# Kernel optimization log

Measured on AMD Instinct MI355X. Metric: run time of the kernel, lower is better.

## Reference

```python
import jax
import jax.numpy as jnp
from jax import lax
import numpy as np

D_MODEL = 1024
BATCH = 2
SEQ = 8192
DEPTH = 4

GRID_W = 64
CTX_LEN = 256
EPS = 1e-6

POOL_WIDTH = 512
POOL_WINDOWS = (2, 4, 8, 16)
POOL_GROUP = POOL_WIDTH // len(POOL_WINDOWS)

HY_WIDTH = 512
HY_EMB = 33
HY_BANDS = (HY_EMB - 1) // 2
HY_FILTER_HIDDEN = 64

MLA_HEADS = 8
QK_NOPE = 64
QK_ROPE = 32
QK_DIM = QK_NOPE + QK_ROPE
V_HEAD = 64
Q_LORA = 384
KV_LORA = 256
MLA_SCALE = QK_DIM ** -0.5
ROPE_BASE = 10000.0
Q_BLOCK = 128

D_FF = 4 * D_MODEL
N_BRANCH = 3
N_MOD = 6

OFF_POOL = 0
OFF_HY = OFF_POOL + POOL_WIDTH
OFF_Q = OFF_HY + 3 * HY_WIDTH
OFF_KV = OFF_Q + Q_LORA
OFF_GATE = OFF_KV + KV_LORA + QK_ROPE
D_IN = OFF_GATE + N_BRANCH * D_MODEL


def rmsnorm(x, g):
    xf = x.astype(jnp.float32)
    y = xf * lax.rsqrt(jnp.mean(xf * xf, axis=-1, keepdims=True) + EPS)
    return (y * g.astype(jnp.float32)).astype(x.dtype)


def axial_rope_tables(n_rows):
    f32 = jnp.float32
    rows = jnp.repeat(jnp.arange(n_rows, dtype=f32), GRID_W)
    cols = jnp.tile(jnp.arange(GRID_W, dtype=f32), n_rows)
    half = QK_ROPE // 2
    inv = ROPE_BASE ** (-jnp.arange(0, half, 2, dtype=f32) / half)
    ar = rows[:, None] * inv
    ac = cols[:, None] * inv
    ang = jnp.concatenate([ar, ar, ac, ac], axis=-1)
    return jnp.cos(ang), jnp.sin(ang)


def apply_axial_rope(x, cos, sin):
    q = QK_ROPE // 4
    rot = jnp.concatenate([-x[..., q:2 * q], x[..., :q], -x[..., 3 * q:], x[..., 2 * q:3 * q]], axis=-1)
    return x * cos.astype(x.dtype) + rot * sin.astype(x.dtype)


def pool_mixer(p, w_group, scale):
    f32 = jnp.float32
    b_, L, _ = p.shape
    pf = p.astype(f32)
    cs = jnp.concatenate([jnp.zeros((b_, 1, POOL_WIDTH), f32), jnp.cumsum(pf, axis=1)], axis=1)
    t = jnp.arange(L)
    outs = []
    for gi, w in enumerate(POOL_WINDOWS):
        lo = jnp.clip(t - w // 2, 0, L)
        hi = jnp.clip(t + w // 2, 0, L)
        sl = slice(gi * POOL_GROUP, (gi + 1) * POOL_GROUP)
        csg = cs[:, :, sl]
        mean = (jnp.take(csg, hi, axis=1) - jnp.take(csg, lo, axis=1)) / (hi - lo).astype(f32)[None, :, None]
        outs.append(mean - pf[:, :, sl])
    u = jnp.stack(outs, axis=2).astype(p.dtype)
    u = jnp.einsum('blgc,gcd->blgd', u, w_group).reshape(b_, L, POOL_WIDTH)
    return u * scale


def short_conv(u, w, b):
    up = jnp.pad(u, ((0, 0), (1, 1), (0, 0)))
    return up[:, :-2] * w[0] + up[:, 1:-1] * w[1] + up[:, 2:] * w[2] + b


def hyena_filter(L, w1, b1, freq1, w2, b2, freq2, w3, decay):
    f32 = jnp.float32
    t = jnp.linspace(0.0, 1.0, L, dtype=f32)[:, None]
    omega = 2.0 * np.pi * jnp.arange(L, dtype=f32)[:, None] / L
    bands = jnp.linspace(1e-4, HY_BANDS - 1, HY_BANDS, dtype=f32)[None, :]
    z = jnp.concatenate([t, jnp.cos(omega * bands), -jnp.sin(omega * bands)], axis=-1)
    hid = jnp.sin(freq1.astype(f32) * (z @ w1.astype(f32) + b1.astype(f32)))
    hid = jnp.sin(freq2.astype(f32) * (hid @ w2.astype(f32) + b2.astype(f32)))
    h = (hid @ w3.astype(f32)).reshape(L, 2, HY_WIDTH)
    h = h * jnp.exp(-t[:, :, None] * jnp.abs(decay.astype(f32)))
    h_fwd, h_bwd = h[:, 0], h[1:, 1]
    l1 = jnp.sum(jnp.abs(h_fwd), axis=0) + jnp.sum(jnp.abs(h_bwd), axis=0)
    filt = jnp.concatenate([h_fwd, jnp.zeros((1, HY_WIDTH), f32), h_bwd[::-1]], axis=0)
    return filt / l1


def long_conv(u, filt):
    L = u.shape[1]
    u_f = jnp.fft.rfft(u.astype(jnp.float32), n=2 * L, axis=1)
    f_f = jnp.fft.rfft(filt, n=2 * L, axis=0)
    y = jnp.fft.irfft(u_f * f_f[None], n=2 * L, axis=1)[:, :L]
    return y.astype(u.dtype)


def hyena_mixer(u, lp):
    L = u.shape[1]
    x0, x1, v = jnp.split(short_conv(u, lp['hy_conv_w'], lp['hy_conv_b']), 3, axis=-1)
    filt = hyena_filter(L, lp['hy_f_w1'], lp['hy_f_b1'], lp['hy_f_freq1'], lp['hy_f_w2'],
                        lp['hy_f_b2'], lp['hy_f_freq2'], lp['hy_f_w3'], lp['hy_decay'])
    zv = v * x1
    return x0 * (long_conv(zv, filt) + zv * lp['hy_bias'])


def mla_query(c_q, q_norm_g, w_uq, cos, sin):
    b_, L, _ = c_q.shape
    q = (rmsnorm(c_q, q_norm_g) @ w_uq).reshape(b_, L, MLA_HEADS, QK_DIM)
    if cos is None:
        return q
    q_pe = apply_axial_rope(q[..., QK_NOPE:], cos[None, :, None, :], sin[None, :, None, :])
    return jnp.concatenate([q[..., :QK_NOPE], q_pe], axis=-1)


def mla_kv(c_kv, kv_norm_g, w_ukv, cos, sin):
    b_, L, _ = c_kv.shape
    kv = (rmsnorm(c_kv[..., :KV_LORA], kv_norm_g) @ w_ukv).reshape(b_, L, MLA_HEADS, QK_NOPE + V_HEAD)
    k_nope, v = kv[..., :QK_NOPE], kv[..., QK_NOPE:]
    k_pe = c_kv[..., KV_LORA:]
    if cos is not None:
        k_pe = apply_axial_rope(k_pe, cos[None], sin[None])
    k_pe = jnp.broadcast_to(k_pe[:, :, None, :], (b_, L, MLA_HEADS, QK_ROPE))
    return jnp.concatenate([k_nope, k_pe], axis=-1), v


def attend(q, k, v):
    s = jnp.einsum('bqhd,bkhd->bhqk', q, k).astype(jnp.float32) * MLA_SCALE
    p = jax.nn.softmax(s, axis=-1).astype(v.dtype)
    return jnp.einsum('bhqk,bkhd->bqhd', p, v)


def blocked_attend(q, k, v):
    b_, L, H, dk = q.shape
    qb = q.reshape(b_, L // Q_BLOCK, Q_BLOCK, H, dk).transpose(1, 0, 2, 3, 4)
    ob = lax.map(lambda qi: attend(qi, k, v), qb)
    return ob.transpose(1, 0, 2, 3, 4).reshape(b_, L, H, V_HEAD)


def token_mix(proj, k_ctx, v_ctx, lp, cos, sin):
    b_, L, _ = proj.shape
    ga, gb, gc = jnp.split(jax.nn.sigmoid(proj[..., OFF_GATE:]), N_BRANCH, axis=-1)
    a = pool_mixer(proj[..., OFF_POOL:OFF_HY], lp['pool_w'], lp['pool_scale']) @ lp['pool_out']
    b = hyena_mixer(proj[..., OFF_HY:OFF_Q], lp) @ lp['hy_out']
    q = mla_query(proj[..., OFF_Q:OFF_KV], lp['q_norm_g'], lp['w_uq'], cos, sin)
    if cos is None:
        o = attend(q, k_ctx, v_ctx)
    else:
        k_lat, v_lat = mla_kv(proj[..., OFF_KV:OFF_GATE], lp['kv_norm_g'], lp['w_ukv'], cos, sin)
        o = blocked_attend(q, jnp.concatenate([k_ctx, k_lat], axis=1), jnp.concatenate([v_ctx, v_lat], axis=1))
    cm = o.reshape(b_, L, MLA_HEADS * V_HEAD) @ lp['w_o']
    return (ga * a + gb * b + gc * cm) @ lp['w_out']


def sq_relu_mlp(x, w1, w2):
    return jnp.square(jax.nn.relu(x @ w1)) @ w2


def setup_inputs(seed: int = 0) -> dict:
    key = jax.random.key(seed)
    ks = iter(jax.random.split(key, 40))
    f32 = jnp.float32

    def nrm(shape, s):
        return jax.random.normal(next(ks), shape, f32) * s

    def gain(shape):
        return 1.0 + nrm(shape, 0.02)

    L_ = DEPTH
    return {
        'x': nrm((BATCH, SEQ, D_MODEL), 1.0),
        'c': nrm((BATCH, D_MODEL), 1.0),
        'ctx': nrm((BATCH, CTX_LEN, D_MODEL), 1.0),
        'c_ctx': nrm((D_MODEL,), 1.0),
        'w_mod': nrm((L_, D_MODEL, N_MOD * D_MODEL), 0.5 * D_MODEL ** -0.5),
        'b_mod': nrm((L_, N_MOD * D_MODEL), 0.02),
        'norm1_g': gain((L_, D_MODEL)),
        'norm2_g': gain((L_, D_MODEL)),
        'w_in': nrm((L_, D_MODEL, D_IN), D_MODEL ** -0.5),
        'pool_w': nrm((L_, len(POOL_WINDOWS), POOL_GROUP, POOL_GROUP), POOL_GROUP ** -0.5),
        'pool_scale': 1.0 + nrm((L_, POOL_WIDTH), 0.1),
        'pool_out': nrm((L_, POOL_WIDTH, D_MODEL), POOL_WIDTH ** -0.5),
        'hy_conv_w': nrm((L_, 3, 3 * HY_WIDTH), 3 ** -0.5),
        'hy_conv_b': nrm((L_, 3 * HY_WIDTH), 0.02),
        'hy_f_w1': nrm((L_, HY_EMB, HY_FILTER_HIDDEN), HY_EMB ** -0.5),
        'hy_f_b1': nrm((L_, HY_FILTER_HIDDEN), 0.1),
        'hy_f_freq1': 1.0 + nrm((L_, HY_FILTER_HIDDEN), 0.1),
        'hy_f_w2': nrm((L_, HY_FILTER_HIDDEN, HY_FILTER_HIDDEN), HY_FILTER_HIDDEN ** -0.5),
        'hy_f_b2': nrm((L_, HY_FILTER_HIDDEN), 0.1),
        'hy_f_freq2': 1.0 + nrm((L_, HY_FILTER_HIDDEN), 0.1),
        'hy_f_w3': nrm((L_, HY_FILTER_HIDDEN, 2 * HY_WIDTH), HY_FILTER_HIDDEN ** -0.5),
        'hy_decay': jax.random.uniform(next(ks), (L_, 2, HY_WIDTH), f32, 3.0, 15.0),
        'hy_bias': nrm((L_, HY_WIDTH), 0.5),
        'hy_out': nrm((L_, HY_WIDTH, D_MODEL), HY_WIDTH ** -0.5),
        'q_norm_g': gain((L_, Q_LORA)),
        'w_uq': nrm((L_, Q_LORA, MLA_HEADS * QK_DIM), Q_LORA ** -0.5),
        'kv_norm_g': gain((L_, KV_LORA)),
        'w_ukv': nrm((L_, KV_LORA, MLA_HEADS * (QK_NOPE + V_HEAD)), KV_LORA ** -0.5),
        'w_o': nrm((L_, MLA_HEADS * V_HEAD, D_MODEL), (MLA_HEADS * V_HEAD) ** -0.5),
        'w_out': nrm((L_, D_MODEL, D_MODEL), D_MODEL ** -0.5),
        'w_ff1': nrm((L_, D_MODEL, D_FF), D_MODEL ** -0.5),
        'w_ff2': nrm((L_, D_FF, D_MODEL), D_FF ** -0.5),
        'final_g': gain((D_MODEL,)),
    }


def reference(x, c, ctx, c_ctx, w_mod, b_mod, norm1_g, norm2_g, w_in, pool_w, pool_scale, pool_out,
              hy_conv_w, hy_conv_b, hy_f_w1, hy_f_b1, hy_f_freq1, hy_f_w2, hy_f_b2, hy_f_freq2, hy_f_w3,
              hy_decay, hy_bias, hy_out, q_norm_g, w_uq, kv_norm_g, w_ukv, w_o, w_out, w_ff1, w_ff2,
              final_g):
    ROWS = x.shape[1] // GRID_W
    cos, sin = axial_rope_tables(ROWS)
    s_lat = jax.nn.silu(c)
    s_ctx = jax.nn.silu(c_ctx)
    h, hc = x, ctx
    for l in range(DEPTH):
        lp = {
            'pool_w': pool_w[l], 'pool_scale': pool_scale[l], 'pool_out': pool_out[l],
            'hy_conv_w': hy_conv_w[l], 'hy_conv_b': hy_conv_b[l],
            'hy_f_w1': hy_f_w1[l], 'hy_f_b1': hy_f_b1[l], 'hy_f_freq1': hy_f_freq1[l],
            'hy_f_w2': hy_f_w2[l], 'hy_f_b2': hy_f_b2[l], 'hy_f_freq2': hy_f_freq2[l],
            'hy_f_w3': hy_f_w3[l], 'hy_decay': hy_decay[l], 'hy_bias': hy_bias[l], 'hy_out': hy_out[l],
            'q_norm_g': q_norm_g[l], 'w_uq': w_uq[l], 'kv_norm_g': kv_norm_g[l], 'w_ukv': w_ukv[l],
            'w_o': w_o[l], 'w_out': w_out[l],
        }
        last = l == DEPTH - 1
        sh1, sc1, g1, sh2, sc2, g2 = jnp.split((s_lat @ w_mod[l] + b_mod[l])[:, None, :], N_MOD, axis=-1)
        mod_c = s_ctx @ w_mod[l] + b_mod[l]
        sh1c, sc1c = mod_c[:D_MODEL], mod_c[D_MODEL:2 * D_MODEL]
        xn = rmsnorm(h, norm1_g[l]) * (1 + sc1) + sh1
        xnc = rmsnorm(hc, norm1_g[l]) * (1 + sc1c) + sh1c
        if last:
            proj_c = None
            ckv_c = xnc @ w_in[l][:, OFF_KV:OFF_GATE]
# ... rest of the reference not shown
```

## Files before the change

kernel.hip:

```cpp
#include <hip/hip_runtime.h>
#include <hip/hip_cooperative_groups.h>
#include <cstdio>
namespace cg = cooperative_groups;

typedef unsigned short u16;
using bf16x8 = __attribute__((ext_vector_type(8))) short;
using f32x4 = __attribute__((ext_vector_type(4))) float;
using f32x16 = __attribute__((ext_vector_type(16))) float;

constexpr int D = 1024, SEQ = 8192, CTX = 256, SP = 8448, MROWS = 16896, NMT = 66;
constexpr int DIN = 5792, DINP = 5888, DFF = 4096;
constexpr int OFF_HY = 512, OFF_Q = 2048, OFF_KV = 2432, OFF_GATE = 2720;
constexpr int NT = 512;
constexpr float EPS = 1e-6f;

constexpr size_t WS_H = 0;
constexpr size_t WS_PROJ = WS_H + (size_t)MROWS * D * 4;
constexpr size_t WS_U = WS_PROJ + (size_t)MROWS * DINP * 2;
constexpr size_t WS_Y = WS_U + (size_t)MROWS * 512 * 2;
constexpr size_t WS_O = WS_Y + (size_t)MROWS * 512 * 2;
constexpr size_t WS_Q = WS_O + (size_t)MROWS * 512 * 2;
constexpr size_t WS_K = WS_Q + (size_t)16 * SP * 96 * 2;
constexpr size_t WS_VT = WS_K + (size_t)16 * SP * 96 * 2;
constexpr size_t WS_ZV = WS_VT + (size_t)16 * 64 * SP * 2;
constexpr size_t WS_HID2 = WS_ZV + (size_t)512 * SP * 8;
constexpr size_t WS_HID2C = WS_HID2 + (size_t)4 * 8192 * 64 * 4;
constexpr size_t WS_MOD = WS_HID2C + (size_t)4 * 256 * 64 * 4;
constexpr size_t WS_ROPE = WS_MOD + (size_t)4 * 3 * 6144 * 4;
constexpr size_t WS_TW = WS_ROPE + (size_t)128 * 8 * 8;
constexpr size_t WS_WPE = WS_TW + (size_t)16384 * 8;
constexpr size_t WS_BAR = WS_WPE + (size_t)4 * 1024 * 512 * 2;
constexpr size_t WS_END = WS_BAR + 1024;
constexpr size_t WO_IN = 0;
constexpr size_t WO_FF1 = WO_IN + (size_t)DINP * 1024 * 2;
constexpr size_t WO_FF2 = WO_FF1 + (size_t)4096 * 1024 * 2;
constexpr size_t WO_OUT = WO_FF2 + (size_t)4096 * 1024 * 2;
constexpr size_t WO_HY = WO_OUT + (size_t)1024 * 1024 * 2;
constexpr size_t WO_WO = WO_HY + (size_t)1024 * 512 * 2;
constexpr size_t WO_PE = WO_WO + (size_t)1024 * 512 * 2;
constexpr size_t WO_UQ = WO_PE + (size_t)1024 * 512 * 2;
constexpr size_t WO_UKV = WO_UQ + (size_t)768 * 384 * 2;
constexpr size_t WO_FILT = WO_UKV + (size_t)1024 * 256 * 2;
constexpr size_t WO_END = WO_FILT + (size_t)1024 * 8192 * 2;
constexpr size_t WS_W3T = WS_HID2 + (size_t)4 * 8192 * 64 * 2;

constexpr int AUX_OFF = 147456;
constexpr int LDS_BYTES = AUX_OFF + 8192;

struct Params {
  const float* in[33];
  float* out;
  char* ws;
  int ph_lo, ph_hi;
};

struct Ctx { const unsigned long long* intab; char* ws; float* out; };
__device__ __forceinline__ const float* pin(const Ctx& c, int i) {
  unsigned long long v = c.intab[i];
  unsigned lo = __builtin_amdgcn_readfirstlane((unsigned)v), hi = __builtin_amdgcn_readfirstlane((unsigned)(v >> 32));
  return (const float*)(((unsigned long long)hi << 32) | lo);
}

typedef __bf16 hwbf2 __attribute__((ext_vector_type(2)));
typedef float hwf2 __attribute__((ext_vector_type(2)));
__device__ __forceinline__ unsigned pk2(float a, float b) {
  hwf2 v = {a, b};
  hwbf2 r = __builtin_convertvector(v, hwbf2);
  return __builtin_bit_cast(unsigned, r);
}
__device__ __forceinline__ u16 f2bf(float f) { return (u16)(pk2(f, 0.f) & 0xffffu); }
__device__ __forceinline__ float bf2f(u16 b) { return __uint_as_float(((unsigned)b) << 16); }
__device__ __forceinline__ float shx(float v, int o) {
  int l = __builtin_amdgcn_mbcnt_hi(~0u, __builtin_amdgcn_mbcnt_lo(~0u, 0u));
  asm volatile("" : "+v"(l));
  return __int_as_float(__builtin_amdgcn_ds_bpermute((l ^ o) << 2, __float_as_int(v)));
}
__device__ __forceinline__ float wave_sum(float v) {
#pragma unroll
  for (int o = 1; o < 64; o <<= 1) v += shx(v, o);
  return v;
}
__device__ __forceinline__ int grp_of_row(int m) {
  int tile = m >> 8, b = tile / 33, t33 = tile - b * 33;
  return t33 == 0 ? 2 : b;
}
__device__ __forceinline__ float2 cmul(float2 a, float2 b) { return make_float2(a.x * b.x - a.y * b.y, a.x * b.y + a.y * b.x); }

__device__ __forceinline__ int tid_l() { int t = threadIdx.x; asm volatile("" : "+v"(t)); return t; }
__device__ __forceinline__ void grid_barrier(unsigned* bar, unsigned target) {
  asm volatile("s_waitcnt vmcnt(0)" ::: "memory");
  __syncthreads();
  if (threadIdx.x == 0) {
    __builtin_amdgcn_fence(__ATOMIC_RELEASE, "agent");
    asm volatile("s_waitcnt vmcnt(0)" ::: "memory");
    __hip_atomic_fetch_add(bar, 1u, __ATOMIC_RELAXED, __HIP_MEMORY_SCOPE_AGENT);
    while (__hip_atomic_load(bar, __ATOMIC_RELAXED, __HIP_MEMORY_SCOPE_AGENT) < target) __builtin_amdgcn_s_sleep(2);
    __builtin_amdgcn_fence(__ATOMIC_ACQUIRE, "agent");
    asm volatile("s_waitcnt vmcnt(0)" ::: "memory");
  }
  __syncthreads();
}
#define WAIT_V(n) asm volatile("s_waitcnt vmcnt(%0)" ::"n"(n) : "memory")
#define SCHED() __builtin_amdgcn_sched_barrier(0)
#define RAW_BARRIER() do { asm volatile("s_waitcnt lgkmcnt(0)" ::: "memory"); __builtin_amdgcn_s_barrier(); } while (0)

constexpr float QSCALE = 0.10206207261596575f * 1.4426950408889634f;
enum { EM_PROJ = 0, EM_SQRELU = 1, EM_RESID = 2, EM_RESID_AT = 3, EM_FILT = 4, EM_Q = 6, EM_KV = 7 };
struct Epi {
  int mode;
  char* ws;
  const float* gate;
  const float2* rope_lds;
  u16* filt_out;
  __device__ __forceinline__ void proj(int row, int col, f32x4 v) const {
    {
      u16* out = (u16*)(ws + WS_PROJ);
#pragma unroll
      for (int j = 0; j < 4; ++j) out[(size_t)(row + j) * DINP + col] = f2bf(v[j]);
    }
  }
  __device__ __forceinline__ void sqrelu(int row, int col, f32x4 v) const {
    {
      u16* out = (u16*)(ws + WS_PROJ);
#pragma unroll
      for (int j = 0; j < 4; ++j) { float r = fmaxf(v[j], 0.f); out[(size_t)(row + j) * DFF + col] = f2bf(r * r); }
    }
  }
  __device__ __forceinline__ void resid(int row, int col, f32x4 v) const {
    {
      float* h = (float*)(ws + WS_H);
      float g = gate[grp_of_row(row) * 6144 + col];
#pragma unroll
      for (int j = 0; j < 4; ++j) unsafeAtomicAdd(h + (size_t)(row + j) * D + col, g * v[j]);
    }
  }
  __device__ __forceinline__ void filt(int row, int col, f32x4 v) const {
    uint2 o;
    o.x = pk2(v[0], v[1]);
    o.y = pk2(v[2], v[3]);
    *(uint2*)(filt_out + (size_t)col * 8192 + row) = o;
  }
  __device__ __forceinline__ void q(int row, int col, f32x4 v) const {
    {
      u16* Q = (u16*)(ws + WS_Q);
      const float2* rope = rope_lds;
      int head = col / 96, d = col - head * 96;
      int b = row / SP, pos0 = row - b * SP;
      bool isrope = (d >= 64) && (pos0 >= CTX);
      int rd = d - 64;
#pragma unroll
      for (int j = 0; j < 4; ++j) {
        float val = v[j];
        float partner = shx(val, 8);
        int pos = pos0 + j;
        if (isrope) {
          int t = pos - CTX, idx = (rd < 16) ? (t >> 6) : (t & 63);
          float2 cs = rope[idx * 8 + (rd & 7)];
          float sgn = (rd & 8) ? 1.f : -1.f;
          val = val * cs.x + sgn * partner * cs.y;
        }
        Q[((size_t)(b * 8 + head) * SP + pos) * 96 + d] = f2bf(val * QSCALE);
      }
    }
  }
  __device__ __forceinline__ void kv(int row, int col, f32x4 v) const {
    {
      u16* Kb = (u16*)(ws + WS_K);
      u16* Vt = (u16*)(ws + WS_VT);
      int head = col >> 7, j2 = col & 127;
      int b = row / SP, pos0 = row - b * SP;
      if (j2 < 64) {
#pragma unroll
        for (int j = 0; j < 4; ++j) Kb[((size_t)(b * 8 + head) * SP + pos0 + j) * 96 + j2] = f2bf(v[j]);
      } else {
        uint2 o;
        o.x = pk2(v[0], v[1]);
        o.y = pk2(v[2], v[3]);
        *(uint2*)(Vt + ((size_t)(b * 8 + head) * 64 + (j2 - 64)) * SP + pos0) = o;
      }
    }
  }
};
struct GD { const u16* A; int lda; const u16* Bt; int ldb; int K; int nN; int mode; int ks; };

constexpr int G_TILE_B = 256 * 64 * 2, G_STAGE_B = 2 * G_TILE_B;
__device__ __forceinline__ int lds_byte(int r, int c) {
  int st = (r >> 4) * 2 + (c >> 5), ob = (r & 15) * 64 + (c & 31) * 2;
  return st * 1024 + (ob ^ (((ob >> 9) & 1) << 5));
}
__device__ __forceinline__ void stage_rc(int b, int& R, int& C) {
  int st = b >> 10, sb = b & 1023, swz = sb ^ (((sb >> 9) & 1) << 5);
  R = (st / 2) * 16 + swz / 64;
  C = (st % 2) * 32 + (swz % 64) / 2;
}

template <int MI>
__device__ __forceinline__ void gemm_core(const u16* __restrict__ A, int lda, const u16* __restrict__ Bt, int ldb, int K,
                                          int brow, int bcol, char* shm, f32x4 (&acc)[MI][4]) {
  constexpr int TILE_A = MI * 32 * 64 * 2, TILE_BB = 256 * 64 * 2, STAGE = TILE_A + TILE_BB;
  const int tid = tid_l(), wid = tid >> 6, lane = tid & 63, wr = wid >> 2, wc = wid & 3, fr = lane & 15, fq = lane >> 4;
  const u16* Ab = A + (size_t)brow * lda;
  const u16* Bb = Bt + (size_t)bcol * ldb;
  int sR[4], sC[4];
#pragma unroll
  for (int i = 0; i < 4; ++i) stage_rc(wid * 1024 + i * 8192 + lane * 16, sR[i], sC[i]);
#define SA(b) (shm + (b) * STAGE)
#define SB(b) (shm + (b) * STAGE + TILE_A)
#define GLDS_STAGE(buf, kt)                                                                                              \
  do {                                                                                                                   \
    _Pragma("unroll") for (int i = 0; i < 4; ++i) {                                                                      \
      if (i < MI / 2)                                                                                                    \
        __builtin_amdgcn_global_load_lds((const unsigned*)(Ab + (size_t)sR[i] * lda + (kt) * 64 + sC[i]),                \
                                         (unsigned*)(SA(buf) + wid * 1024 + i * 8192), 16, 0, 0);                        \
      __builtin_amdgcn_global_load_lds((const unsigned*)(Bb + (size_t)sR[i] * ldb + (kt) * 64 + sC[i]),                  \
                                       (unsigned*)(SB(buf) + wid * 1024 + i * 8192), 16, 0, 0);                          \
    }                                                                                                                    \
  } while (0)
  const int nt = K / 64;
  GLDS_STAGE(0, 0);
  WAIT_V(0);
  __syncthreads();
  for (int t = 0; t < nt; ++t) {
    const int cur = t & 1;
    if (t + 1 < nt) GLDS_STAGE(cur ^ 1, t + 1);
#pragma unroll
    for (int ks = 0; ks < 2; ++ks) {
      bf16x8 At[MI], Bf[4];
#pragma unroll
      for (int m = 0; m < MI; ++m) At[m] = *(const bf16x8*)(SA(cur) + lds_byte(wr * (MI * 16) + m * 16 + fr, ks * 32 + fq * 8));
#pragma unroll
      for (int n = 0; n < 4; ++n) Bf[n] = *(const bf16x8*)(SB(cur) + lds_byte(wc * 64 + n * 16 + fr, ks * 32 + fq * 8));
#pragma unroll
      for (int m = 0; m < MI; ++m)
#pragma unroll
        for (int n = 0; n < 4; ++n) acc[m][n] = __builtin_amdgcn_mfma_f32_16x16x32_bf16(At[m], Bf[n], acc[m][n], 0, 0, 0);
      SCHED();
    }
    WAIT_V(0);
    __syncthreads();
  }
#undef SA
#undef SB
#undef GLDS_STAGE
}

template <class EpiT>
__device__ __forceinline__ void gemm_tile(const u16* __restrict__ A, int lda, const u16* __restrict__ Bt, int ldb, int K,
                                          int brow, int bcol, char* shm, const EpiT& epi) {
  const int tid = tid_l(), wid = tid >> 6, lane = tid & 63, wr = wid >> 2, wc = wid & 3, fr = lane & 15, fq = lane >> 4;
  f32x4 acc[8][4];
#pragma unroll
  for (int m = 0; m < 8; ++m)
#pragma unroll
    for (int n = 0; n < 4; ++n) acc[m][n] = (f32x4){0.f, 0.f, 0.f, 0.f};
  gemm_core<8>(A, lda, Bt, ldb, K, brow, bcol, shm, acc);
#define EPI_LOOP(CALL)                                                                              \
  _Pragma("unroll") for (int m = 0; m < 8; ++m) _Pragma("unroll") for (int n = 0; n < 4; ++n) {      \
    const int row = brow + wr * 128 + m * 16 + fq * 4, col = bcol + wc * 64 + n * 16 + fr;           \
    const f32x4 v = acc[m][n];                                                                        \
    CALL;                                                                                             \
  }
  if (epi.mode == EM_PROJ) { EPI_LOOP(epi.proj(row, col, v)) }
  else if (epi.mode == EM_SQRELU) { EPI_LOOP(epi.sqrelu(row, col, v)) }
  else if (epi.mode == EM_RESID_AT) { EPI_LOOP(epi.resid(row, col, v)) }
  else if (epi.mode == EM_RESID) {
    float* h = (float*)(epi.ws + WS_H);
    float g4[4];
#pragma unroll
    for (int n = 0; n < 4; ++n) g4[n] = epi.gate[grp_of_row(brow) * 6144 + bcol + wc * 64 + n * 16 + fr];
    float hv[8][4][4];
    float* hp0 = h + (size_t)(brow + wr * 128 + fq * 4) * D + bcol + wc * 64 + fr;
#define H_LOAD(m) _Pragma("unroll") for (int n = 0; n < 4; ++n) _Pragma("unroll") for (int j = 0; j < 4; ++j) hv[m][n][j] = hp0[(size_t)((m) * 16 + j) * D + n * 16]
#define H_STORE(m) _Pragma("unroll") for (int n = 0; n < 4; ++n) _Pragma("unroll") for (int j = 0; j < 4; ++j) hp0[(size_t)((m) * 16 + j) * D + n * 16] = hv[m][n][j] + g4[n] * acc[m][n][j]
    H_LOAD(0); H_LOAD(1);
    SCHED();
    H_STORE(0); H_LOAD(2); SCHED();
    H_STORE(1); H_LOAD(3); SCHED();
    H_STORE(2); H_LOAD(4); SCHED();
    H_STORE(3); H_LOAD(5); SCHED();
    H_STORE(4); H_LOAD(6); SCHED();
    H_STORE(5); H_LOAD(7); SCHED();
    H_STORE(6); H_STORE(7);
#undef H_LOAD
#undef H_STORE
  }
  else if (epi.mode == EM_FILT) { EPI_LOOP(epi.filt(row, col, v)) }
  else if (epi.mode == EM_Q) { EPI_LOOP(epi.q(row, col, v)) }
  else { EPI_LOOP(epi.kv(row, col, v)) }
#undef EPI_LOOP
}

__device__ __forceinline__ void mix_tile(const Ctx& p, int l, int pm, int pn, char* shm) {
  constexpr int TILE_A = 128 * 64 * 2, TILE_BB = 256 * 64 * 2, STAGE = TILE_A + TILE_BB;
  const int tid = tid_l(), wid = tid >> 6, lane = tid & 63, wr = wid >> 2, wc = wid & 3, fr = lane & 15, fq = lane >> 4;
  const int brow = pm * 128, bcol = pn * 256;
  const u16* projb = (const u16*)(p.ws + WS_PROJ);
  char* wo = (char*)p.out;
#define SA(b) (shm + (b) * STAGE)
#define SB(b) (shm + (b) * STAGE + TILE_A)
#define MIX_STAGE(buf, kt)                                                                                               \
  do {                                                                                                                   \
    const int br_ = (kt) >> 3, ko_ = ((kt) & 7) * 64;                                                                    \
    const u16* Ab_ = (const u16*)(p.ws + (br_ == 0 ? WS_U : br_ == 1 ? WS_Y : WS_O)) + (size_t)brow * 512 + ko_;         \
    const u16* Bb_ = (br_ == 0 ? (const u16*)(p.ws + WS_WPE) + (size_t)l * 1024 * 512 : (const u16*)(wo + (br_ == 1 ? WO_HY : WO_WO))) + (size_t)bcol * 512 + ko_;        \
    _Pragma("unroll") for (int i = 0; i < 4; ++i) {                                                                      \
      int sR_, sC_; stage_rc(wid * 1024 + i * 8192 + lane * 16, sR_, sC_);                                              \
      if (i < 2)                                                                                                         \
        __builtin_amdgcn_global_load_lds((const unsigned*)(Ab_ + sR_ * 512 + sC_),                           \
                                         (unsigned*)(SA(buf) + wid * 1024 + i * 8192), 16, 0, 0);                        \
      __builtin_amdgcn_global_load_lds((const unsigned*)(Bb_ + sR_ * 512 + sC_),                             \
                                       (unsigned*)(SB(buf) + wid * 1024 + i * 8192), 16, 0, 0);                          \
    }                                                                                                                    \
  } while (0)
  f32x4 tot[4][4], acc[4][4];
#pragma unroll
  for (int m = 0; m < 4; ++m)
#pragma unroll
    for (int n = 0; n < 4; ++n) { tot[m][n] = (f32x4){0.f, 0.f, 0.f, 0.f}; acc[m][n] = (f32x4){0.f, 0.f, 0.f, 0.f}; }
  MIX_STAGE(0, 0);
  MIX_STAGE(1, 1);
  WAIT_V(6);
  RAW_BARRIER();
  int cur = 0;
#pragma unroll 1
  for (int br = 0; br < 3; ++br) {
    unsigned gpk[4][4][2];
    const u16* gp = projb + (size_t)(brow + wr * 64 + fq * 4) * DINP + OFF_GATE + br * 1024 + bcol + wc * 64 + fr;
#define GATE_LOAD(m)                                                                                   \
    _Pragma("unroll") for (int n = 0; n < 4; ++n) _Pragma("unroll") for (int j2 = 0; j2 < 2; ++j2) {       \
      unsigned lo = gp[(size_t)((m) * 16 + 2 * j2) * DINP + n * 16], hi = gp[(size_t)((m) * 16 + 2 * j2 + 1) * DINP + n * 16]; \
      gpk[m][n][j2] = lo | (hi << 16);                                                                     \
    }
    GATE_LOAD(0); GATE_LOAD(1); GATE_LOAD(2);
#pragma unroll 1
    for (int kk = 0; kk < 8; ++kk) {
      const int t = br * 8 + kk;
      { int nx = cur + 2; if (nx >= 3) nx -= 3; if (t + 2 < 24) MIX_STAGE(nx, t + 2); }
#pragma unroll
      for (int ks = 0; ks < 2; ++ks) {
        bf16x8 At[2], Bf[4];
#pragma unroll
        for (int n = 0; n < 4; ++n) Bf[n] = *(const bf16x8*)(SB(cur) + lds_byte(wc * 64 + n * 16 + fr, ks * 32 + fq * 8));
#pragma unroll
        for (int mh = 0; mh < 2; ++mh) {
#pragma unroll
          for (int m = 0; m < 2; ++m) At[m] = *(const bf16x8*)(SA(cur) + lds_byte(wr * 64 + (mh * 2 + m) * 16 + fr, ks * 32 + fq * 8));
#pragma unroll
          for (int m = 0; m < 2; ++m)
#pragma unroll
            for (int n = 0; n < 4; ++n) acc[mh * 2 + m][n] = __builtin_amdgcn_mfma_f32_16x16x32_bf16(At[m], Bf[n], acc[mh * 2 + m][n], 0, 0, 0);
          SCHED();
        }
      }
      if (t + 2 < 24) WAIT_V(6); else WAIT_V(0);
      RAW_BARRIER();
      cur = (cur == 2) ? 0 : cur + 1;
    }
    GATE_LOAD(3);
#undef GATE_LOAD
#pragma unroll
    for (int m = 0; m < 4; ++m)
#pragma unroll
      for (int n = 0; n < 4; ++n)
#pragma unroll
        for (int j = 0; j < 4; ++j) {
          const unsigned w = gpk[m][n][j >> 1];
          const float gv = __uint_as_float((j & 1) ? (w & 0xffff0000u) : (w << 16));
          tot[m][n][j] += acc[m][n][j] / (1.f + __expf(-gv));
          acc[m][n][j] = 0.f;
        }
  }
  u16* mixb = (u16*)(p.ws + WS_ZV);
#pragma unroll
  for (int m = 0; m < 4; ++m)
#pragma unroll
    for (int n = 0; n < 4; ++n)
#pragma unroll
      for (int j = 0; j < 4; ++j)
        mixb[(size_t)(brow + wr * 64 + m * 16 + fq * 4 + j) * D + bcol + wc * 64 + n * 16 + fr] = f2bf(tot[m][n][j]);
#undef SA
#undef SB
#undef MIX_STAGE
}

__device__ __forceinline__ void tile_map(int t, int nM, int nN, int& pm, int& pn) {
  int nwg = nM * nN, wgid = t;
  {
    int q = nwg / 8, r = nwg % 8, xcd = wgid % 8, off = wgid / 8;
    wgid = (xcd < r ? xcd * (q + 1) : r * (q + 1) + (xcd - r) * q) + off;
  }
  int nig = 8 * nN, gid = wgid / nig, fm = gid * 8, gsz = min(nM - fm, 8);
// ... 430 lines not shown
  constexpr int q = 1 << LQ;
  if (LQ == 12) {
    float2 w[8];
#pragma unroll
    for (int b8 = 0; b8 < 8; ++b8) w[b8] = tw[b8 * NT + tid];
#pragma unroll
    for (int b8 = 0; b8 < 8; ++b8) { int u = b8 * NT + tid; if (INV) bf_inv(X, u, q, w[b8]); else bf_fwd(X, u, q, w[b8]); }
  } else if (LQ == 10) {
#pragma unroll 2
    for (int b8 = 0; b8 < 8; ++b8) {
      int u = b8 * NT + tid, j = u & 1023, base = ((u >> 10) << 12) + j;
      float2 w = (b8 & 1) ? twr[1] : twr[0];
      if (INV) bf_inv(X, base, q, w); else bf_fwd(X, base, q, w);
    }
  } else {
    const int j = tid & (q - 1);
    const float2 w = (LQ == 0) ? make_float2(1.f, 0.f) : twr[2 + (8 - LQ) / 2];
#pragma unroll 2
    for (int b8 = 0; b8 < 8; ++b8) {
      int u = b8 * NT + tid, base = ((u >> LQ) << (LQ + 2)) + j;
      if (INV) bf_inv(X, base, q, w); else bf_fwd(X, base, q, w);
    }
  }
  __syncthreads();
}
__device__ __forceinline__ void fft_load_tw(const float2* __restrict__ tw, int tid, float2 (&twr)[6]) {
  twr[0] = tw[tid << 2];
  twr[1] = tw[(512 + tid) << 2];
  twr[2] = tw[(tid & 255) << 4];
  twr[3] = tw[(tid & 63) << 6];
  twr[4] = tw[(tid & 15) << 8];
  twr[5] = tw[(tid & 3) << 10];
}
__device__ __forceinline__ void fft_dif(float2* X, const float2* __restrict__ tw, const float2 (&twr)[6]) {
  const int tid = tid_l();
  fft_pass<false, 12>(X, tw, twr, tid); fft_pass<false, 10>(X, tw, twr, tid); fft_pass<false, 8>(X, tw, twr, tid); fft_pass<false, 6>(X, tw, twr, tid);
  fft_pass<false, 4>(X, tw, twr, tid); fft_pass<false, 2>(X, tw, twr, tid); fft_pass<false, 0>(X, tw, twr, tid);
}
__device__ __forceinline__ void fft_dit_inv(float2* X, const float2* __restrict__ tw, const float2 (&twr)[6]) {
  const int tid = tid_l();
  fft_pass<true, 0>(X, tw, twr, tid); fft_pass<true, 2>(X, tw, twr, tid); fft_pass<true, 4>(X, tw, twr, tid); fft_pass<true, 6>(X, tw, twr, tid);
  fft_pass<true, 8>(X, tw, twr, tid); fft_pass<true, 10>(X, tw, twr, tid); fft_pass<true, 12>(X, tw, twr, tid);
}
__device__ __forceinline__ float block_sum(float v, float* red) {
  v = wave_sum(v);
  __syncthreads();
  { const int tb = tid_l(); if ((tb & 63) == 0) red[tb >> 6] = v; }
  __syncthreads();
  float s = red[0] + red[1] + red[2] + red[3] + red[4] + red[5] + red[6] + red[7];
  __syncthreads();
  return s;
}

__device__ __forceinline__ void fft_task(const Ctx& p, int l, int c, char* smem) {
  float2* X = (float2*)smem;
  float* aux = (float*)(smem + AUX_OFF);
  float* red = aux + 128;
  const int tid = tid_l();
  const float2* tw = (const float2*)(p.ws + WS_TW);
  float2 twr[6];
  fft_load_tw(tw, tid, twr);
  const float* w3 = pin(p, 20) + (size_t)l * 64 * 1024;
  if (tid < 64) { aux[tid] = w3[tid * 1024 + c]; aux[64 + tid] = w3[tid * 1024 + 512 + c]; }
  __syncthreads();
  const float dF = fabsf(pin(p, 21)[(l * 2 + 0) * 512 + c]), dB = fabsf(pin(p, 21)[(l * 2 + 1) * 512 + c]);
  const float bias = pin(p, 22)[l * 512 + c];
  float2* zp = (float2*)(p.ws + WS_ZV) + (size_t)c * SP;
  float l1 = 0.f;
  {
    const u16* ff = (const u16*)((const char*)p.out + WO_FILT) + (size_t)c * 8192 + tid;
    const u16* fb = ff + (size_t)512 * 8192;
    u16 rf[16], rb[16];
#pragma unroll
    for (int i = 0; i < 16; ++i) { rf[i] = ff[i * NT]; rb[i] = fb[i * NT]; }
#pragma unroll
    for (int i = 0; i < 16; ++i) {
      int t = i * NT + tid;
      float tl = (float)t * (1.f / 8191.f);
      float hf = bf2f(rf[i]) * expf(-tl * dF);
      float hb = bf2f(rb[i]) * expf(-tl * dB);
      X[xi(t)] = make_float2(hf, 0.f);
      if (t >= 1) { X[xi(16384 - t)] = make_float2(hb, 0.f); l1 += fabsf(hf) + fabsf(hb); }
      else { X[xi(8192)] = make_float2(0.f, 0.f); l1 += fabsf(hf); }
    }
  }
  float l1tot = block_sum(l1, red);
  fft_dif(X, tw, twr);
  float2 F[32];
  {
    float s = 1.f / (l1tot * 16384.f);
#pragma unroll
    for (int i = 0; i < 32; ++i) { float2 v = X[xi(i * NT + tid)]; F[i] = make_float2(v.x * s, v.y * s); }
  }
  __syncthreads();
#pragma unroll 8
  for (int i = 0; i < 16; ++i) {
    int t = i * NT + tid;
    X[xi(t)] = zp[CTX + t];
    X[xi(8192 + t)] = make_float2(0.f, 0.f);
  }
  __syncthreads();
  fft_dif(X, tw, twr);
#pragma unroll
  for (int i = 0; i < 32; ++i) { int idx = xi(i * NT + tid); X[idx] = cmul(X[idx], F[i]); }
  __syncthreads();
  fft_dit_inv(X, tw, twr);
  {
    float2 zz[16];
#pragma unroll
    for (int i = 0; i < 16; ++i) zz[i] = zp[CTX + i * NT + tid];
#pragma unroll
    for (int i = 0; i < 16; ++i) {
      int t = i * NT + tid;
      float2 y = X[xi(t)];
      zp[CTX + t] = make_float2(y.x + bias * zz[i].x, y.y + bias * zz[i].y);
    }
  }
  __syncthreads();
  {
    float* hFc = (float*)smem;
    float* hBc = hFc + 256;
    float2* zc = (float2*)(hBc + 256);
    float l1c = 0.f;
    if (tid < 256) {
      int t = tid;
      const float* hc = (const float*)(p.ws + WS_HID2C) + (size_t)l * 64 * 256 + t;
      float hf = 0.f, hb = 0.f;
#pragma unroll 16
      for (int k = 0; k < 64; ++k) { float v = hc[k * 256]; hf += v * aux[k]; hb += v * aux[64 + k]; }
      float tl = (float)t * (1.f / 255.f);
      hf *= expf(-tl * dF);
      hb *= expf(-tl * dB);
      hFc[t] = hf;
      hBc[t] = hb;
      l1c = fabsf(hf) + (t >= 1 ? fabsf(hb) : 0.f);
      zc[t] = zp[t];
    }
    float l1ct = block_sum(l1c, red);
    const int bb = tid >> 8, t = tid & 255;
    float acc = 0.f;
    for (int s = 0; s < 256; ++s) {
      float kf = (s <= t) ? hFc[t - s] : hBc[s - t];
      float2 z = zc[s];
      acc += kf * (bb ? z.y : z.x);
    }
    float2 z = zc[t];
    ((float*)zp)[t * 2 + bb] = acc / l1ct + bias * (bb ? z.y : z.x);
    __syncthreads();
  }
}

constexpr int AT_KT = 128, AT_KP = 208, AT_VP = 264, AT_STAGE = AT_KT * AT_KP + 64 * AT_VP;
__device__ __forceinline__ void attn_task(const Ctx& p, int bh, int qb, char* smem) {
  const int tid = tid_l(), wid = tid >> 6, lane = tid & 63, r = lane & 31, hh = lane >> 5;
  const u16* Qp = (const u16*)(p.ws + WS_Q) + ((size_t)bh * SP + qb * 256) * 96;
  const u16* Kp = (const u16*)(p.ws + WS_K) + (size_t)bh * SP * 96;
  const u16* Vp = (const u16*)(p.ws + WS_VT) + (size_t)bh * 64 * SP;
  const int nkt = (qb == 0) ? 2 : 66;
  bf16x8 qf[6];
#pragma unroll
  for (int ks = 0; ks < 6; ++ks) qf[ks] = *(const bf16x8*)(Qp + (size_t)(wid * 32 + r) * 96 + ks * 16 + hh * 8);
  f32x16 o0, o1;
#pragma unroll
  for (int i = 0; i < 16; ++i) { o0[i] = 0.f; o1[i] = 0.f; }
  float mrun = 0.f, lrun = 0.f;
  const u16* src[5];
  int dst[5];
#pragma unroll
  for (int i = 0; i < 5; ++i) {
    int ch = tid + i * NT;
    if (i < 3) { int row = ch / 12, cc = ch - row * 12; src[i] = Kp + (size_t)row * 96 + cc * 8; dst[i] = row * AT_KP + cc * 16; }
    else { int v = ch - 1536, row = v >> 4, cc = v & 15; src[i] = Vp + (size_t)row * SP + cc * 8; dst[i] = AT_KT * AT_KP + row * AT_VP + cc * 16; }
  }
  uint4 st[5];
#define AT_LOAD(t)                                                                                   \
  do {                                                                                               \
    _Pragma("unroll") for (int i = 0; i < 5; ++i) st[i] = *(const uint4*)(src[i] + (size_t)(t) * (i < 3 ? AT_KT * 96 : AT_KT)); \
  } while (0)
#define AT_WRITE(buf)                                                                                \
  do {                                                                                               \
    char* base_ = smem + (buf) * AT_STAGE;                                                           \
    _Pragma("unroll") for (int i = 0; i < 5; ++i) {                                                  \
      uint2* d_ = (uint2*)(base_ + dst[i]);                                                          \
      d_[0] = make_uint2(st[i].x, st[i].y);                                                          \
      d_[1] = make_uint2(st[i].z, st[i].w);                                                          \
    }                                                                                                \
  } while (0)
#define AT_QK(S, kb)                                                                                 \
  __builtin_amdgcn_s_setprio(1);                                                                     \
  _Pragma("unroll") for (int ks = 0; ks < 6; ++ks) {                                                 \
    bf16x8 a_ = *(const bf16x8*)(Ks + ((kb) * 32 + r) * AT_KP + ks * 32 + hh * 16);                  \
    S = __builtin_amdgcn_mfma_f32_32x32x16_bf16(a_, qf[ks], S, 0, 0, 0);                             \
  }                                                                                                  \
  __builtin_amdgcn_s_setprio(0);
#define AT_SOFT_PV(S, kb)                                                                            \
  _Pragma("unroll") for (int i = 0; i < 16; ++i) { S[i] = __builtin_amdgcn_exp2f(S[i]); ps += S[i]; pmx = fmaxf(pmx, S[i]); } \
  _Pragma("unroll") for (int sI = 0; sI < 2; ++sI) {                                                 \
    union { bf16x8 v; unsigned u[4]; } pu;                                                           \
    _Pragma("unroll") for (int j = 0; j < 4; ++j) pu.u[j] = pk2(S[8 * sI + 2 * j], S[8 * sI + 2 * j + 1]); \
    const int koff = ((kb) * 32 + 16 * sI + 4 * hh) * 2;                                             \
    union { bf16x8 v; uint2 h2[2]; } va, vb;                                                         \
    va.h2[0] = *(const uint2*)(Vs + r * AT_VP + koff);                                               \
    va.h2[1] = *(const uint2*)(Vs + r * AT_VP + koff + 16);                                          \
    vb.h2[0] = *(const uint2*)(Vs + (32 + r) * AT_VP + koff);                                        \
    vb.h2[1] = *(const uint2*)(Vs + (32 + r) * AT_VP + koff + 16);                                   \
    o0 = __builtin_amdgcn_mfma_f32_32x32x16_bf16(va.v, pu.v, o0, 0, 0, 0);                           \
    o1 = __builtin_amdgcn_mfma_f32_32x32x16_bf16(vb.v, pu.v, o1, 0, 0, 0);                           \
  }
  AT_LOAD(0);
  AT_WRITE(0);
  __syncthreads();
  for (int t = 0; t < nkt; ++t) {
    const int cur = t & 1;
    if (t + 1 < nkt) AT_LOAD(t + 1);
    const char* Ks = smem + cur * AT_STAGE;
    const char* Vs = Ks + AT_KT * AT_KP;
    const float nm = -mrun;
    f32x16 sA, sB;
    float ps = 0.f, pmx = 0.f;
#pragma unroll
    for (int i = 0; i < 16; ++i) sA[i] = nm;
    AT_QK(sA, 0)
#pragma unroll
    for (int i = 0; i < 16; ++i) sB[i] = nm;
    AT_QK(sB, 1)
    AT_SOFT_PV(sA, 0)
#pragma unroll
    for (int i = 0; i < 16; ++i) sA[i] = nm;
    AT_QK(sA, 2)
    AT_SOFT_PV(sB, 1)
#pragma unroll
    for (int i = 0; i < 16; ++i) sB[i] = nm;
    AT_QK(sB, 3)
    AT_SOFT_PV(sA, 2)
    AT_SOFT_PV(sB, 3)
    lrun += ps;
    pmx = fmaxf(pmx, shx(pmx, 32));
    if (__any(pmx > 256.f)) {
      const float delta = pmx > 256.f ? ceilf(__log2f(pmx)) : 0.f;
      const float alpha = __builtin_amdgcn_exp2f(-delta);
      mrun += delta;
      lrun *= alpha;
#pragma unroll
      for (int i = 0; i < 16; ++i) { o0[i] *= alpha; o1[i] *= alpha; }
    }
    if (t + 1 < nkt) AT_WRITE(cur ^ 1);
    __syncthreads();
  }
  const float ltot = lrun + shx(lrun, 32);
  const float inv = 1.f / ltot;
  const int b = bh >> 3, head = bh & 7;
  u16* Op = (u16*)(p.ws + WS_O) + ((size_t)b * SP + qb * 256 + wid * 32 + r) * 512 + head * 64;
#pragma unroll
  for (int g = 0; g < 4; ++g) {
    uint2 w0, w1;
    w0.x = pk2(o0[4 * g] * inv, o0[4 * g + 1] * inv);
    w0.y = pk2(o0[4 * g + 2] * inv, o0[4 * g + 3] * inv);
    w1.x = pk2(o1[4 * g] * inv, o1[4 * g + 1] * inv);
    w1.y = pk2(o1[4 * g + 2] * inv, o1[4 * g + 3] * inv);
    *(uint2*)(Op + 8 * g + 4 * hh) = w0;
    *(uint2*)(Op + 32 + 8 * g + 4 * hh) = w1;
  }
#undef AT_LOAD
#undef AT_WRITE
#undef AT_QK
#undef AT_SOFT_PV
}

__device__ __forceinline__ void hypost_task(const Ctx& p, int task, char* smem) {
  const int tid = tid_l(), lane = tid & 63, wid = tid >> 6;
  const int tile64 = task >> 1, ch0 = (task & 1) * 256;
  const int m0 = tile64 * 64, b = m0 / SP, pos0 = m0 - b * SP;
  float* T = (float*)smem;
  const float* ZV = (const float*)(p.ws + WS_ZV);
#pragma unroll 8
  for (int cc = 0; cc < 32; ++cc) {
    int c = wid * 32 + cc;
    T[c * 65 + lane] = ZV[((size_t)(ch0 + c) * SP + pos0 + lane) * 2 + b];
  }
  __syncthreads();
  u16* Y = (u16*)(p.ws + WS_Y);
  const int c = tid & 255, th = tid >> 8;
  u16* yp = Y + (size_t)(m0 + th * 32) * 512 + ch0 + c;
  u16 yv[32];
#pragma unroll
  for (int i = 0; i < 32; ++i) yv[i] = yp[(size_t)i * 512];
#pragma unroll
  for (int i = 0; i < 32; ++i) yp[(size_t)i * 512] = f2bf(bf2f(yv[i]) * T[c * 65 + th * 32 + i]);
  __syncthreads();
}

#ifndef PHMASK
#define PHMASK 0xFFFF
#endif
#define PHON(k) (((PHMASK) >> (k)) & 1)
constexpr int NPH = 1 + 4 * 10 + 1;
__global__ void __launch_bounds__(NT, 2) mega(Params prm) {
  __shared__ __attribute__((aligned(1024))) char smem[LDS_BYTES];
  cg::grid_group grid = cg::this_grid();
  const int bid = blockIdx.x, nb = gridDim.x;
  {
    unsigned long long* it = (unsigned long long*)(smem + AUX_OFF + 6144);
    if (threadIdx.x < 33) it[threadIdx.x] = (unsigned long long)prm.in[threadIdx.x];
    __syncthreads();
  }
  if (prm.ph_lo == 0) {
    Ctx p;
    p.intab = (const unsigned long long*)(smem + AUX_OFF + 6144);
    p.ws = prm.ws;
    p.out = prm.out;
    const int bid = blockIdx.x, nb = gridDim.x;
      if (PHON(10)) {
      p0_misc(p);
      for (int t = bid; t < 192; t += nb) p0_mod_task(p, t, smem);
      for (int t = bid; t < 528; t += nb) p0_hid_task(p, t, smem);
      for (int t = bid; t < 128; t += nb) { const int w = (t + 64) & 127; wpe_task(p, w >> 5, w & 31, smem); }
      }
  }
  unsigned nbar = 0;
  for (int ph = prm.ph_lo; ph < prm.ph_hi; ++ph) {
    Ctx p;
    p.intab = (const unsigned long long*)(smem + AUX_OFF + 6144);
    p.ws = prm.ws;
    p.out = prm.out;
    asm volatile("" : "+s"(p.ws), "+s"(p.out));
    float* modall = (float*)(p.ws + WS_MOD);
    u16* proj = (u16*)(p.ws + WS_PROJ);
    u16* xn = (u16*)(p.ws + WS_U);
    char* wo = (char*)p.out;
    if (ph == 0) {
    } else if (ph == NPH - 1) {
      if (PHON(11)) final_norm(p);
    } else {
      const int l = (ph - 1) / 10, sp = (ph - 1) % 10;
      const float* modl = modall + (size_t)l * 3 * 6144;
      GD* tab = (GD*)(smem + AUX_OFF + 4096);
      int ng = 0, nN0 = 0, nN1 = 0, nsplit = 1;
      bool seq = false;
      const float* gate = modl;
      if (sp == 0 && PHON(0)) {
        wt_phase(p, l, smem);
        norm_rows(p, pin(p, 6) + l * 1024, modl, 0, 1, xn);
      } else if (sp == 1 && PHON(1)) {
        if (threadIdx.x == 0) tab[0] = GD{xn, 1024, (const u16*)(wo + WO_IN), 1024, 1024, 23, EM_PROJ, 1};
        ng = 1; nN0 = 23;
      } else if (sp == 2 && PHON(2)) {
        for (int t = bid; t < 264 * 6; t += nb) premix_task(p, l, t, smem);
        {
          Epi ef{EM_FILT, p.ws, gate, nullptr, (u16*)(wo + WO_FILT)};
          const u16* hA = (const u16*)(p.ws + WS_HID2) + (size_t)l * 8192 * 64;
          const u16* wB = (const u16*)(p.ws + WS_W3T) + (size_t)l * 1024 * 64;
#pragma unroll 1
          for (int t = nb - 1 - bid; t < 128; t += nb) gemm_tile(hA, 64, wB, 64, 64, (t >> 2) * 256, (t & 3) * 256, smem, ef);
        }
      } else if (sp == 3 && PHON(3)) {
        for (int t = bid; t < 512; t += nb) fft_task(p, l, t, smem);
        if (threadIdx.x == 0) {
          tab[0] = GD{proj + OFF_Q, DINP, (const u16*)(wo + WO_UQ), 384, 384, 3, EM_Q, 1};
          tab[1] = GD{proj + OFF_KV, DINP, (const u16*)(wo + WO_UKV), 256, 256, 4, EM_KV, 1};
        }
        ng = 2; nN0 = 3; nN1 = 4;
        for (int i = tid_l(); i < 1024; i += NT) ((float2*)(smem + 131072))[i] = ((const float2*)(p.ws + WS_ROPE))[i];
      } else if (sp == 4 && PHON(4)) {
        for (int t = bid; t < 528; t += nb) {
          int bh, qb;
          if (t < 512) { int rnd = t >> 8, w = t & 255; bh = (w & 7) + 8 * rnd; qb = 1 + (w >> 3); }
          else { bh = t - 512; qb = 0; }
          attn_task(p, bh, qb, smem);
        }
        for (int t = bid; t < 528; t += nb) hypost_task(p, t, smem);
      } else if (sp == 5 && PHON(5)) {
        for (int t = bid; t < 8 * 68; t += nb) {
          const int x = t & 7, g = t >> 3, pm = (g >> 2) * 8 + x;
          if (pm < 132) mix_tile(p, l, pm, g & 3, smem);
        }
      } else if (sp == 6 && PHON(6)) {
        if (threadIdx.x == 0) tab[0] = GD{(const u16*)(p.ws + WS_ZV), 1024, (const u16*)(wo + WO_OUT), 1024, 1024, 4, EM_RESID, 4};
        ng = 1; nN0 = 4; nsplit = 4;
        gate = modl + 2 * 1024;
      } else if (sp == 7 && PHON(7)) {
        norm_rows(p, pin(p, 7) + l * 1024, modl, 3, 4, xn);
      } else if (sp == 8 && PHON(8)) {
        if (threadIdx.x == 0) tab[0] = GD{xn, 1024, (const u16*)(wo + WO_FF1), 1024, 1024, 16, EM_SQRELU, 1};
        ng = 1; nN0 = 16;
      } else if (sp == 9 && PHON(9)) {
        if (threadIdx.x == 0) tab[0] = GD{proj, DFF, (const u16*)(wo + WO_FF2), 4096, 4096, 4, EM_RESID, 8};
        ng = 1; nN0 = 4; nsplit = 8;
        gate = modl + 5 * 1024;
      }
      if (ng > 0) {
        __syncthreads();
        const int nt0 = (nsplit > 1) ? (64 * nN0 + 2 * nN0 * nsplit) : NMT * nN0, ntot = seq ? nt0 : nt0 + NMT * nN1;
        const int nseq = seq ? ng : 1;
        const int nitems = ((ntot - bid + nb - 1) / nb) * nseq;
#pragma unroll 1
        for (int it = 0; it < nitems; ++it) {
          int t = bid + (it / nseq) * nb, gi = it % nseq, tt = t;
          if (!seq && t >= nt0) { gi = 1; tt = t - nt0; }
          const volatile GD* gp = tab + gi;
          unsigned long long a64 = (unsigned long long)gp->A, b64 = (unsigned long long)gp->Bt;
          a64 = ((unsigned long long)(unsigned)__builtin_amdgcn_readfirstlane((unsigned)(a64 >> 32)) << 32) | (unsigned long long)(unsigned)__builtin_amdgcn_readfirstlane((unsigned)a64);
          b64 = ((unsigned long long)(unsigned)__builtin_amdgcn_readfirstlane((unsigned)(b64 >> 32)) << 32) | (unsigned long long)(unsigned)__builtin_amdgcn_readfirstlane((unsigned)b64);
          const int lda = __builtin_amdgcn_readfirstlane(gp->lda), ldb = __builtin_amdgcn_readfirstlane(gp->ldb);
          const int K = __builtin_amdgcn_readfirstlane(gp->K), nN = __builtin_amdgcn_readfirstlane(gp->nN);
          const int ks = __builtin_amdgcn_readfirstlane(gp->ks);
          const int mode = __builtin_amdgcn_readfirstlane(gp->mode);
          int pm, pn, Kuse = K, emode = mode;
          if (ks > 1) {
            const int nlat = 64 * nN;
            if (tt < nlat) { int pm64; tile_map(tt, 64, nN, pm64, pn); pm = (pm64 >> 5) * 33 + 1 + (pm64 & 31); }
            else {
              int u = tt - nlat, kp = u % ks, tile = u / ks;
              pm = (tile / nN) * 33; pn = tile % nN;
              Kuse = K / ks; emode = EM_RESID_AT;
              a64 += (unsigned long long)kp * Kuse * 2; b64 += (unsigned long long)kp * Kuse * 2;
            }
          } else tile_map(tt, NMT, nN, pm, pn);
          Epi e{emode, p.ws, gate, (const float2*)(smem + 131072), nullptr};
          gemm_tile((const u16*)a64, lda, (const u16*)b64, ldb, Kuse, pm * 256, pn * 256, smem, e);
        }
      }
    }
    if (ph + 1 < prm.ph_hi) {
      if (ph == prm.ph_lo) grid.sync();
      else { ++nbar; grid_barrier((unsigned*)(prm.ws + WS_BAR), nbar * gridDim.x); }
    }
  }
}

extern "C" void kernel_launch(void* const* d_in, const int* in_sizes, int n_in, void* d_out, int out_size, void* d_ws,
                              size_t ws_size, hipStream_t stream) {
  static int grid_blocks = 0;
  if (grid_blocks == 0) {
    if (n_in != 33 || ws_size < WS_END || (size_t)out_size * 4 < WO_END) {
      fprintf(stderr, "kernel_launch: unexpected sizes n_in=%d ws=%zu (need %zu) out=%d\n", n_in, ws_size, (size_t)WS_END, out_size);
      grid_blocks = -1;
      return;
    }
    int dev = 0, cus = 0, per_cu = 0;
    hipGetDevice(&dev);
    hipDeviceGetAttribute(&cus, hipDeviceAttributeMultiprocessorCount, dev);
    hipOccupancyMaxActiveBlocksPerMultiprocessor(&per_cu, mega, NT, 0);
    if (per_cu < 1) per_cu = 1;
    if (per_cu > 1) per_cu = 1;
    grid_blocks = cus * per_cu;
  }
  if (grid_blocks < 0) return;
  Params p{};
  for (int i = 0; i < 33; ++i) p.in[i] = (const float*)d_in[i];
  p.out = (float*)d_out;
  p.ws = (char*)d_ws;
  p.ph_lo = 0;
  p.ph_hi = NPH;
  (void)hipMemsetAsync((char*)d_ws + WS_BAR, 0, 1024, stream);
  void* args[] = {&p};
  hipError_t e = hipLaunchCooperativeKernel((void*)mega, dim3(grid_blocks), dim3(NT), args, 0, stream);
  if (e != hipSuccess) fprintf(stderr, "cooperative launch failed: %s (grid %d)\n", hipGetErrorString(e), grid_blocks);
}
```

Before: 7.679 ms.

## Replace flat grid barrier with hierarchical per-XCD two-level barrier

Swaps the single global atomic counter barrier between phases for a two-level barrier. Blocks first arrive on a counter for their own XCD, and only the last arriver per XCD touches a top-level counter; the others spin on a per-XCD generation word. This is meant to cut cross-XCD atomic contention and polling traffic on the single barrier word across about 40 phase barriers. It adds spin timeouts, a larger barrier workspace, and depends on the XCC id register read being correct.

Result: faster. 7.185 ms (-6.4%).

```diff
diff --git a/kernel.hip b/kernel.hip
--- a/kernel.hip
+++ b/kernel.hip
@@ -30,7 +30,7 @@
 constexpr size_t WS_TW = WS_ROPE + (size_t)128 * 8 * 8;
 constexpr size_t WS_WPE = WS_TW + (size_t)16384 * 8;
 constexpr size_t WS_BAR = WS_WPE + (size_t)4 * 1024 * 512 * 2;
-constexpr size_t WS_END = WS_BAR + 1024;
+constexpr size_t WS_END = WS_BAR + 16384;
 constexpr size_t WO_IN = 0;
 constexpr size_t WO_FF1 = WO_IN + (size_t)DINP * 1024 * 2;
 constexpr size_t WO_FF2 = WO_FF1 + (size_t)4096 * 1024 * 2;
@@ -87,6 +87,68 @@
 __device__ __forceinline__ float2 cmul(float2 a, float2 b) { return make_float2(a.x * b.x - a.y * b.y, a.x * b.y + a.y * b.x); }
 
 __device__ __forceinline__ int tid_l() { int t = threadIdx.x; asm volatile("" : "+v"(t)); return t; }
+#define XB_TMO      128
+#define XB_XCNT(j)  (256  + 64 * (j))
+#define XB_XSUB(j)  (1280 + 64 * (j))
+#define XB_XGEN(j)  (2304 + 64 * (j))
+#define XB_TOP      3328
+#define XB_TOPGEN   3392
+#define XCD_BAR_WORDS 3456
+#define XB_SPIN_CAP (1u << 18)
+#define LAS __attribute__((address_space(3)))
+__device__ __forceinline__ unsigned xb_ld(unsigned* p)              { return __hip_atomic_load(p, __ATOMIC_RELAXED, __HIP_MEMORY_SCOPE_AGENT); }
+__device__ __forceinline__ unsigned xb_add(unsigned* p, unsigned v) { return __hip_atomic_fetch_add(p, v, __ATOMIC_RELAXED, __HIP_MEMORY_SCOPE_AGENT); }
+__device__ __forceinline__ unsigned xb_xcc_id() { return (unsigned)__builtin_amdgcn_s_getreg((3 << 11) | 20) & 0xFu; }
+#define XB_SPIN(cond, bar) do { unsigned _sp = 0; while (cond) { __builtin_amdgcn_s_sleep(1); \
+    if ((++_sp & 255u) == 0u) { if (xb_ld(&(bar)[XB_TMO])) break; if (_sp > XB_SPIN_CAP) { atomicAdd(&(bar)[XB_TMO], 1u); break; } } } } while (0)
+struct XcdBarrier { unsigned* bar; unsigned x; volatile LAS unsigned* st; };
+__device__ __forceinline__ XcdBarrier xcd_barrier_post(unsigned* bar, volatile LAS unsigned* st) {
+    XcdBarrier b; b.bar = bar; b.x = xb_xcc_id(); b.st = st;
+    if (threadIdx.x == 0) (void)xb_add(&bar[XB_XCNT(b.x)], 1u);
+    return b;
+}
+__device__ __forceinline__ void xcd_barrier_complete(unsigned* bar, unsigned x, unsigned& nloc, unsigned& nx) {
+    const unsigned G = gridDim.x * gridDim.y * gridDim.z;
+    unsigned sum, cnt, mine, sp = 0u;
+    for (;;) {
+        sum = 0u; cnt = 0u; mine = 0u;
+#pragma unroll
+        for (unsigned j = 0; j < 16; ++j) { const unsigned c = xb_ld(&bar[XB_XCNT(j)]); sum += c; cnt += (c > 0u) ? 1u : 0u; mine = (j == x) ? c : mine; }
+        if (sum == G) break;
+        __builtin_amdgcn_s_sleep(1);
+        if ((++sp & 255u) == 0u) { if (xb_ld(&bar[XB_TMO])) break; if (sp > XB_SPIN_CAP) { atomicAdd(&bar[XB_TMO], 1u); break; } }
+    }
+    nloc = mine > 0u ? mine : 1u; nx = cnt > 0u ? cnt : 1u;
+}
+__device__ __forceinline__ void xcd_barrier(const XcdBarrier& b) {
+    asm volatile("s_waitcnt vmcnt(0)" ::: "memory");
+    __syncthreads();
+    if (threadIdx.x == 0) {
+        unsigned* bar = b.bar;
+        __builtin_amdgcn_s_waitcnt(0);
+        unsigned nloc = b.st[0], nx = b.st[1];
+        if (nloc == 0u) { xcd_barrier_complete(bar, b.x, nloc, nx); b.st[0] = nloc; b.st[1] = nx; }
+        const unsigned old = xb_add(&bar[XB_XSUB(b.x)], 1u);
+        const unsigned gen = old / nloc;
+        if (old + 1u == (gen + 1u) * nloc) {
+            __builtin_amdgcn_fence(__ATOMIC_RELEASE, "agent");
+            asm volatile("s_waitcnt vmcnt(0)" ::: "memory");
+            const unsigned og = xb_add(&bar[XB_TOP], 1u);
+            const unsigned tg = og / nx;
+            if (og + 1u == (tg + 1u) * nx) xb_add(&bar[XB_TOPGEN], 1u);
+            else XB_SPIN(xb_ld(&bar[XB_TOPGEN]) == tg, bar);
+            __builtin_amdgcn_fence(__ATOMIC_ACQUIRE, "agent");
+            xb_add(&bar[XB_XGEN(b.x)], 1u);
+            asm volatile("s_waitcnt vmcnt(0)" ::: "memory");
+        } else {
+            XB_SPIN(xb_ld(&bar[XB_XGEN(b.x)]) == gen, bar);
+            __builtin_amdgcn_fence(__ATOMIC_ACQUIRE, "agent");
+            asm volatile("s_waitcnt vmcnt(0)" ::: "memory");
+        }
+    }
+    __syncthreads();
+}
+
 __device__ __forceinline__ void grid_barrier(unsigned* bar, unsigned target) {
   asm volatile("s_waitcnt vmcnt(0)" ::: "memory");
   __syncthreads();
@@ -1123,8 +1185,10 @@
   {
     unsigned long long* it = (unsigned long long*)(smem + AUX_OFF + 6144);
     if (threadIdx.x < 33) it[threadIdx.x] = (unsigned long long)prm.in[threadIdx.x];
-    __syncthreads();
-  }
+    if (threadIdx.x == 0) *(uint4*)(smem + AUX_OFF + 7168) = make_uint4(0u, 0u, 0u, 0u);
+    __syncthreads();
+  }
+  XcdBarrier xbar = xcd_barrier_post((unsigned*)(prm.ws + WS_BAR), (volatile LAS unsigned*)(smem + AUX_OFF + 7168));
   if (prm.ph_lo == 0) {
     Ctx p;
     p.intab = (const unsigned long long*)(smem + AUX_OFF + 6144);
@@ -1244,7 +1308,7 @@
     }
     if (ph + 1 < prm.ph_hi) {
       if (ph == prm.ph_lo) grid.sync();
-      else { ++nbar; grid_barrier((unsigned*)(prm.ws + WS_BAR), nbar * gridDim.x); }
+      else xcd_barrier(xbar);
     }
   }
 }
@@ -1273,7 +1337,7 @@
   p.ws = (char*)d_ws;
   p.ph_lo = 0;
   p.ph_hi = NPH;
-  (void)hipMemsetAsync((char*)d_ws + WS_BAR, 0, 1024, stream);
+  (void)hipMemsetAsync((char*)d_ws + WS_BAR, 0, 16384, stream);
   void* args[] = {&p};
   hipError_t e = hipLaunchCooperativeKernel((void*)mega, dim3(grid_blocks), dim3(NT), args, 0, stream);
   if (e != hipSuccess) fprintf(stderr, "cooperative launch failed: %s (grid %d)\n", hipGetErrorString(e), grid_blocks);
```
